# Kernel optimization log

Measured on AMD Instinct MI355X. Metric: run time of the kernel, lower is better.

## Reference

```python
"""One inference step (DEPTH layers) of a hybrid decoder trunk serving a prompt group and a sample group with shared weights.

Layer (per layer l):
  mods = SiLU(c) @ ada_w + ada_b -> 9 vectors (shift/scale/gate for 3 sub-layers)
  x = x + 1/2 * gate1 * SwiGLU1(modulate(RMSNorm(x)))                 (macaron half-step FFN)
  h = modulate(RMSNorm(x)); [u | q | k | v | g] = h @ w_in            (one combined input projection)
     pooling head group (u, 4 channel groups, causal trailing mean over 2/4/8/16 minus token,
       per-group linear map, per-channel scale)
     retention head group (q,k,v,g: 4 heads, rotary, per-head decay gamma, chunkwise recurrent,
       per-head RMS group norm, swish gate)
  x = x + gate2 * (concat(pool_out, ret_out) @ w_out)                  (one output projection)
  x = x + 1/2 * gate3 * SwiGLU2(modulate(RMSNorm(x)))                 (macaron half-step FFN)
final RMSNorm.

Inputs: x_prompt (BATCH, SEQ, D_MODEL), x_sample (DEC_BATCH, DEC_SEQ, D_MODEL),
  c_prompt (BATCH, D_MODEL), c_sample (DEC_BATCH, D_MODEL),
  state_pool (DEPTH, DEC_BATCH, POOL_BUF, POOL_WIDTH): last 15 pooling-input rows per sequence,
  state_ret (DEPTH, DEC_BATCH, RET_HEADS, RET_HEAD_DIM, RET_HEAD_DIM): retention state matrices,
  then the weights (leading DEPTH axis).
Output tuple: (y_prompt (BATCH, SEQ, D_MODEL), y_sample (DEC_BATCH, DEC_SEQ, D_MODEL),
  pool_prompt (DEPTH, BATCH, POOL_BUF, POOL_WIDTH), ret_prompt (DEPTH, BATCH, RET_HEADS, RET_HEAD_DIM, RET_HEAD_DIM),
  pool_sample (DEPTH, DEC_BATCH, POOL_BUF, POOL_WIDTH), ret_sample (DEPTH, DEC_BATCH, RET_HEADS, RET_HEAD_DIM, RET_HEAD_DIM)).
"""
import math
import jax, jax.numpy as jnp
from jax import lax

D_MODEL = 2048
BATCH = 4
SEQ = 2048
DEPTH = 1
DEC_BATCH = 128
DEC_SEQ = 4
PAST_LEN = 16384

MIX_WIDTH = D_MODEL
POOL_WIDTH = MIX_WIDTH // 2
RET_WIDTH = MIX_WIDTH - POOL_WIDTH
POOL_WINDOWS = (2, 4, 8, 16)
N_POOL_GROUPS = len(POOL_WINDOWS)
POOL_GROUP_DIM = POOL_WIDTH // N_POOL_GROUPS
POOL_BUF = max(POOL_WINDOWS) - 1
RET_HEADS = 4
RET_HEAD_DIM = RET_WIDTH // RET_HEADS
RET_CHUNK = 128
ROPE_BASE = 10000.0
D_FF = 5632
N_MOD = 9
EPS = 1e-6
IN_COLS = POOL_WIDTH + 4 * RET_WIDTH


def rmsnorm(x, gain):
    x32 = x.astype(jnp.float32)
    y = x32 * lax.rsqrt(jnp.mean(x32 * x32, axis=-1, keepdims=True) + EPS)
    return (y * gain.astype(jnp.float32)).astype(x.dtype)


def modulate(h, shift, scale):
    return h * (1 + scale[:, None, :]) + shift[:, None, :]


def swiglu(h, w_gate, w_up, w_down):
    return (jax.nn.silu(h @ w_gate) * (h @ w_up)) @ w_down


def rotary(x, pos):
    half = x.shape[-1] // 2
    inv = ROPE_BASE ** (-jnp.arange(half, dtype=jnp.float32) / half)
    ang = pos[:, None] * inv[None, :]
    cos = jnp.cos(ang)[None, :, None, :]
    sin = jnp.sin(ang)[None, :, None, :]
    x1, x2 = x[..., :half], x[..., half:]
    return jnp.concatenate([x1 * cos - x2 * sin, x2 * cos + x1 * sin], axis=-1)


def pool_mixer(u, buf, pos0, pool_w, pool_scale):
    """u: (B, T, POOL_WIDTH) new pooling inputs; buf: (B, POOL_BUF, POOL_WIDTH) previous rows."""
    B, T, _ = u.shape
    u32 = u.astype(jnp.float32)
    ue = jnp.concatenate([buf.astype(jnp.float32), u32], axis=1)
    cs = jnp.cumsum(ue, axis=1)
    cs = jnp.concatenate([jnp.zeros_like(cs[:, :1]), cs], axis=1)
    end = POOL_BUF + 1
    pos = jnp.arange(T, dtype=jnp.float32) + pos0
    parts = []
    for g, w in enumerate(POOL_WINDOWS):
        sl = slice(g * POOL_GROUP_DIM, (g + 1) * POOL_GROUP_DIM)
        wsum = cs[:, end:end + T, sl] - cs[:, end - w:end - w + T, sl]
        count = jnp.minimum(pos + 1.0, float(w))
        parts.append(wsum / count[None, :, None] - u32[:, :, sl])
    m = jnp.stack(parts, axis=2)
    out = jnp.einsum('btgc,gcd->btgd', m, pool_w.astype(jnp.float32)).reshape(B, T, POOL_WIDTH)
    out = out * pool_scale.astype(jnp.float32)
    new_buf = ue[:, -POOL_BUF:]
    return out.astype(u.dtype), new_buf.astype(buf.dtype)


def retention(q, k, v, s0, pos0):
    """Chunkwise-recurrent retention. q,k,v: (B, T, RET_WIDTH); s0: (B, H, dk, dv)."""
    B, T, _ = q.shape
    C = math.gcd(T, RET_CHUNK)
    n = T // C
    pos = jnp.arange(T, dtype=jnp.float32) + pos0

    def heads(t):
        return t.astype(jnp.float32).reshape(B, T, RET_HEADS, RET_HEAD_DIM)

    qh = rotary(heads(q), pos)
    kh = rotary(heads(k), pos) * (RET_HEAD_DIM ** -0.5)
    vh = heads(v)

    def chunks(t):
        return t.reshape(B, n, C, RET_HEADS, RET_HEAD_DIM).transpose(1, 0, 3, 2, 4)

    log_g = jnp.log(1.0 - jnp.power(2.0, -5.0 - jnp.arange(RET_HEADS, dtype=jnp.float32)))
    idx = jnp.arange(C, dtype=jnp.float32)
    diff = idx[:, None] - idx[None, :]
    intra = jnp.where(diff[None] >= 0, jnp.exp(jnp.maximum(diff, 0.0)[None] * log_g[:, None, None]), 0.0)
    q_dec = jnp.exp((idx + 1.0)[None, :] * log_g[:, None])
    k_dec = jnp.exp((C - 1.0 - idx)[None, :] * log_g[:, None])
    c_dec = jnp.exp(C * log_g)

    def step(S, xs):
        qc, kc, vc = xs
        scores = jnp.einsum('bhnd,bhmd->bhnm', qc, kc) * intra[None]
        o = jnp.einsum('bhnm,bhmv->bhnv', scores, vc)
        o = o + jnp.einsum('bhnd,bhdv->bhnv', qc, S) * q_dec[None, :, :, None]
        S = S * c_dec[None, :, None, None] + jnp.einsum('bhmd,bhmv->bhdv', kc * k_dec[None, :, :, None], vc)
        return S, o

    S, o = lax.scan(step, s0.astype(jnp.float32), (chunks(qh), chunks(kh), chunks(vh)))
    o = o.transpose(1, 0, 3, 2, 4).reshape(B, T, RET_HEADS, RET_HEAD_DIM)
    o = o * lax.rsqrt(jnp.mean(o * o, axis=-1, keepdims=True) + EPS)
    return o.reshape(B, T, RET_WIDTH), S.astype(s0.dtype)


def layer(x, c, pool_buf, ret_state, pos0, lw):
    (ada_w, ada_b, norm_ffn1, ffn1_w_gate, ffn1_w_up, ffn1_w_down, norm_mix, w_in, pool_w,
     pool_scale, w_out, norm_ffn2, ffn2_w_gate, ffn2_w_up, ffn2_w_down) = lw
    mods = jax.nn.silu(c) @ ada_w + ada_b
    sh1, sc1, gt1, sh2, sc2, gt2, sh3, sc3, gt3 = jnp.split(mods, N_MOD, axis=-1)
    h = modulate(rmsnorm(x, norm_ffn1), sh1, sc1)
    x = x + 0.5 * gt1[:, None, :] * swiglu(h, ffn1_w_gate, ffn1_w_up, ffn1_w_down)
    h = modulate(rmsnorm(x, norm_mix), sh2, sc2)
    proj = h @ w_in
    u, q, k, v, g = jnp.split(proj, [POOL_WIDTH, POOL_WIDTH + RET_WIDTH, POOL_WIDTH + 2 * RET_WIDTH,
                                     POOL_WIDTH + 3 * RET_WIDTH], axis=-1)
    pool_out, new_buf = pool_mixer(u, pool_buf, pos0, pool_w, pool_scale)
    ret_out, new_state = retention(q, k, v, ret_state, pos0)
    ret_out = (jax.nn.silu(g.astype(jnp.float32)) * ret_out).astype(x.dtype)
    mix = jnp.concatenate([pool_out, ret_out], axis=-1) @ w_out
    x = x + gt2[:, None, :] * mix
    h = modulate(rmsnorm(x, norm_ffn2), sh3, sc3)
    x = x + 0.5 * gt3[:, None, :] * swiglu(h, ffn2_w_gate, ffn2_w_up, ffn2_w_down)
    return x, new_buf, new_state


def trunk(x, c, pool_state, ret_state, pos0, weights, norm_final):
    new_pool, new_ret = [], []
    for l in range(DEPTH):
        lw = tuple(w[l] for w in weights)
        x, pb, rs = layer(x, c, pool_state[l], ret_state[l], pos0, lw)
        new_pool.append(pb)
        new_ret.append(rs)
    y = rmsnorm(x, norm_final)
    return y, jnp.stack(new_pool), jnp.stack(new_ret)


def setup_inputs(seed: int = 0) -> dict:
    key = jax.random.key(seed)
    ks = jax.random.split(key, 24)
    f = jnp.float32
    D, F = D_MODEL, D_FF

    def nrm(k, shape, scale):
        return jax.random.normal(k, shape, f) * scale

    def gain(k, shape):
        return 1.0 + 0.05 * jax.random.normal(k, shape, f)

    return {
        "x_prompt": nrm(ks[0], (BATCH, SEQ, D), 1.0),
        "x_sample": nrm(ks[1], (DEC_BATCH, DEC_SEQ, D), 1.0),
        "c_prompt": nrm(ks[2], (BATCH, D), 1.0),
        "c_sample": nrm(ks[3], (DEC_BATCH, D), 1.0),
        "state_pool": nrm(ks[4], (DEPTH, DEC_BATCH, POOL_BUF, POOL_WIDTH), 1.0),
        "state_ret": nrm(ks[5], (DEPTH, DEC_BATCH, RET_HEADS, RET_HEAD_DIM, RET_HEAD_DIM), 0.5),
        "ada_w": nrm(ks[6], (DEPTH, D, N_MOD * D), 0.3 * D ** -0.5),
        "ada_b": nrm(ks[7], (DEPTH, N_MOD * D), 0.01),
        "norm_ffn1": gain(ks[8], (DEPTH, D)),
        "ffn1_w_gate": nrm(ks[9], (DEPTH, D, F), D ** -0.5),
        "ffn1_w_up": nrm(ks[10], (DEPTH, D, F), D ** -0.5),
        "ffn1_w_down": nrm(ks[11], (DEPTH, F, D), F ** -0.5),
        "norm_mix": gain(ks[12], (DEPTH, D)),
        "w_in": nrm(ks[13], (DEPTH, D, IN_COLS), D ** -0.5),
        "pool_w": nrm(ks[14], (DEPTH, N_POOL_GROUPS, POOL_GROUP_DIM, POOL_GROUP_DIM), POOL_GROUP_DIM ** -0.5),
        "pool_scale": gain(ks[15], (DEPTH, POOL_WIDTH)),
        "w_out": nrm(ks[16], (DEPTH, MIX_WIDTH, D), MIX_WIDTH ** -0.5),
        "norm_ffn2": gain(ks[17], (DEPTH, D)),
        "ffn2_w_gate": nrm(ks[18], (DEPTH, D, F), D ** -0.5),
        "ffn2_w_up": nrm(ks[19], (DEPTH, D, F), D ** -0.5),
        "ffn2_w_down": nrm(ks[20], (DEPTH, F, D), F ** -0.5),
        "norm_final": gain(ks[21], (D,)),
    }


def reference(x_prompt, x_sample, c_prompt, c_sample, state_pool, state_ret,
              ada_w, ada_b, norm_ffn1, ffn1_w_gate, ffn1_w_up, ffn1_w_down,
              norm_mix, w_in, pool_w, pool_scale, w_out,
              norm_ffn2, ffn2_w_gate, ffn2_w_up, ffn2_w_down, norm_final):
    weights = (ada_w, ada_b, norm_ffn1, ffn1_w_gate, ffn1_w_up, ffn1_w_down, norm_mix, w_in,
               pool_w, pool_scale, w_out, norm_ffn2, ffn2_w_gate, ffn2_w_up, ffn2_w_down)
    bp = x_prompt.shape[0]
    pool0 = jnp.zeros((DEPTH, bp, POOL_BUF, POOL_WIDTH), state_pool.dtype)
    ret0 = jnp.zeros((DEPTH, bp, RET_HEADS, RET_HEAD_DIM, RET_HEAD_DIM), state_ret.dtype)
    y_prompt, pool_prompt, ret_prompt = trunk(x_prompt, c_prompt, pool0, ret0, 0, weights, norm_final)
    y_sample, pool_sample, ret_sample = trunk(x_sample, c_sample, state_pool, state_ret, PAST_LEN,
                                              weights, norm_final)
    return (y_prompt, y_sample, pool_prompt, ret_prompt, pool_sample, ret_sample)
```

## Files before the change

kernel.hip:

```cpp
#include <hip/hip_runtime.h>
#include <cstdio>
#include <cstdint>
#include <cmath>

#ifndef MK_PER_PHASE
#define MK_PER_PHASE 0
#endif

constexpr int DM = 2048, DFF = 5632, SEQ = 2048, NB = 4, DB = 128, DS = 4;
constexpr int MP = NB * SEQ;
constexpr int MS = DB * DS;
constexpr int MTOK = MP + MS;
constexpr int NMODROW = NB + DB;
constexpr int NMOD = 9 * DM;
constexpr int PW = 1024, RW = 1024, HD = 256, NH = 4, CH = 128, NCH = SEQ / CH;
constexpr int INC = PW + 4 * RW;
constexpr int PAST = 16384;
constexpr float EPS = 1e-6f;
constexpr int NPOS = SEQ + DS;

constexpr size_t O_YP = 0, O_YS = (size_t)MP * DM, O_POOLP = O_YS + (size_t)MS * DM, O_RETP = O_POOLP + (size_t)NB * 15 * PW,
                 O_POOLS = O_RETP + (size_t)NB * NH * HD * HD, O_RETS = O_POOLS + (size_t)DB * 15 * PW, O_END = O_RETS + (size_t)DB * NH * HD * HD;

constexpr size_t SLAB_MINUS_X = (size_t)(568 - 210) << 20;

namespace pg8 {
#define PG8_LAS __attribute__((address_space(3)))
typedef unsigned short bf16_t;
typedef short bf16x8 __attribute__((ext_vector_type(8)));
typedef float f32x4 __attribute__((ext_vector_type(4)));
typedef unsigned u32x4 __attribute__((ext_vector_type(4)));
typedef unsigned u32x2 __attribute__((ext_vector_type(2)));
constexpr int BM = 256, BK = 64, HALF = 128, HTB = HALF * BK * 2  , STAGE_BYTES = 8 * HTB, NXCD = 8, WGM = 8;

__host__ __device__ __forceinline__ int lds_byte(int r, int c) { const int st = (r >> 4) * 2 + (c >> 5), rr = r & 15, cc = c & 31, ob = rr * 64 + cc * 2; return st * 1024 + (ob ^ (((ob >> 9) & 1) << 5)); }
__host__ __device__ __forceinline__ void stage_rc(int b, int& R, int& C) { const int st = b / 1024, sb = b % 1024, swz = sb ^ (((sb >> 9) & 1) << 5); R = (st >> 1) * 16 + swz / 64; C = (st & 1) * 32 + (swz % 64) / 2; }
__host__ __device__ __forceinline__ int perm32(int rho) { const int n = rho >> 4, i = rho & 15; return 8 * (i >> 2) + 4 * n + (i & 3); }

struct Unit { int pm, pn, kp; };
struct Gemm { const bf16_t* A; const bf16_t* Bt; int lda, ldb, K, acol, kpiece, wscale; };

struct StaticOrder {
    int nM, nN, nwg, G, c;
    __host__ __device__ __forceinline__ void init(int M, int N, int G_, int c_) { nM = M / BM; nN = N / BM; nwg = nM * nN; G = G_; c = c_; }
    __host__ __device__ __forceinline__ bool next(int i, Unit& u) const {
        const long L = (long)i * G + c; if (L >= nwg) return false;
        int wgid = (int)L; { const int q = nwg / NXCD, r = nwg % NXCD, xcd = wgid % NXCD, off = wgid / NXCD; wgid = (xcd < r ? xcd * (q + 1) : r * (q + 1) + (xcd - r) * q) + off; }
        const int nig = WGM * nN, gid = wgid / nig, fm = gid * WGM, gsz = (nM - fm) < WGM ? (nM - fm) : WGM;
        u.pm = fm + ((wgid % nig) % gsz); u.pn = (wgid % nig) / gsz; u.kp = -1; return true;
    }
    __device__ __forceinline__ void a_ready(const Unit&) const {}
    __device__ __forceinline__ void done(const Unit&) const {}
};

struct SplitOrder {
    int nN, nfull, np, G, c;
    __host__ __device__ __forceinline__ void init(int N, int np_, int G_, int c_) { nN = N / BM; nfull = (MP / BM) * nN; np = np_; G = G_; c = c_; }
    __host__ __device__ __forceinline__ bool next(int i, Unit& u) const {
        const int L = i * G + c;
        int pm, pn, kp; bool ok = true;
        if (L < nfull) {
            int wgid = L; { const int q = nfull / NXCD, xcd = wgid % NXCD, off = wgid / NXCD; wgid = xcd * q + off; }
            const int nig = WGM * nN, gid = wgid / nig, fm = gid * WGM;
            pm = fm + ((wgid % nig) % WGM); pn = (wgid % nig) / WGM; kp = -1;
        } else {
            const int j = L - nfull; ok = j < 2 * nN * np;
            const int t = j / np; kp = j - t * np; pm = MP / BM + t / nN; pn = t % nN;
        }
        u.pm = pm; u.pn = pn; u.kp = kp; return ok;
    }
    __device__ __forceinline__ void a_ready(const Unit&) const {}
    __device__ __forceinline__ void done(const Unit&) const {}
};

__device__ __forceinline__ unsigned cvt_pk_bf16(float lo, float hi) { unsigned r; asm volatile("v_cvt_pk_bf16_f32 %0, %1, %2" : "=v"(r) : "v"(lo), "v"(hi)); return r; }
__device__ __forceinline__ float silu_f(float x) { return x * __builtin_amdgcn_rcpf(1.0f + __builtin_amdgcn_exp2f(-1.4426950408889634f * x)); }
__device__ __forceinline__ float clamp448(float x) { return __builtin_fminf(__builtin_fmaxf(x, -448.0f), 448.0f); }
__device__ __forceinline__ unsigned pk4_fp8(float a, float b, float c, float d) {
    int p = 0; p = __builtin_amdgcn_cvt_pk_fp8_f32(clamp448(a), clamp448(b), p, false); p = __builtin_amdgcn_cvt_pk_fp8_f32(clamp448(c), clamp448(d), p, true); return (unsigned)p; }
__device__ __forceinline__ int modrow_of(int row) { return row < MP ? (row >> 11) : NB + ((row - MP) >> 2); }
__device__ __forceinline__ int ptab_of(int row) { return row < MP ? (row & (SEQ - 1)) : SEQ + ((row - MP) & 3); }

struct EpiSwiglu {
    static constexpr bool PERM = true, AFTER_DRAIN = false;
    unsigned char* O;
    __device__ __forceinline__ void operator()(const f32x4 (&acc)[2][2][4][2], const Unit& u, int wr, int wc, int fr, int fq) const {
        const int row0 = u.pm * BM + wr * 64 + fr, col0 = u.pn * HALF + wc * 32 + 8 * fq;
#pragma unroll
        for (int ai = 0; ai < 2; ++ai)
#pragma unroll
            for (int m = 0; m < 4; ++m) {
                unsigned char* rowp = O + (size_t)(row0 + ai * HALF + m * 16) * DFF + col0;
                const f32x4 g0 = acc[ai][0][m][0], g1 = acc[ai][0][m][1], u0 = acc[ai][1][m][0], u1 = acc[ai][1][m][1];
                u32x2 w;
                w.x = pk4_fp8(silu_f(g0[0]) * u0[0], silu_f(g0[1]) * u0[1], silu_f(g0[2]) * u0[2], silu_f(g0[3]) * u0[3]);
                w.y = pk4_fp8(silu_f(g1[0]) * u1[0], silu_f(g1[1]) * u1[1], silu_f(g1[2]) * u1[2], silu_f(g1[3]) * u1[3]);
                *(u32x2*)rowp = w;
            }
    }
};
struct EpiResid {
    static constexpr bool PERM = false, AFTER_DRAIN = false;
    const float* baseP; const float* baseS; float* out; const float* gate; float coef;
    __device__ __forceinline__ void operator()(const f32x4 (&acc)[2][2][4][2], const Unit& u, int wr, int wc, int fr, int fq) const {
        const int row0 = u.pm * BM + wr * 64 + fr, col0 = u.pn * BM + wc * 32 + 4 * fq;
        if (u.kp < 0) {
#pragma unroll
            for (int ai = 0; ai < 2; ++ai)
#pragma unroll
                for (int m = 0; m < 4; ++m) {
                    const int row = row0 + ai * HALF + m * 16;
                    const float* bp = (row < MP ? baseP + (size_t)row * DM : baseS + (size_t)(row - MP) * DM) + col0;
                    const float* gp = gate + (size_t)modrow_of(row) * NMOD + col0;
                    float* op = out + (size_t)row * DM + col0;
#pragma unroll
                    for (int bj = 0; bj < 2; ++bj)
#pragma unroll
                        for (int n = 0; n < 2; ++n) {
                            const f32x4 bs = *(const f32x4*)(bp + bj * HALF + n * 16), gt = *(const f32x4*)(gp + bj * HALF + n * 16);
                            *(f32x4*)(op + bj * HALF + n * 16) = bs + (gt * coef) * acc[ai][bj][m][n];
                        }
                    if (m & 1) asm volatile("" ::: "memory");
                }
        } else {
#pragma unroll
            for (int ai = 0; ai < 2; ++ai)
#pragma unroll
                for (int m = 0; m < 4; ++m) {
                    const int row = row0 + ai * HALF + m * 16;
                    const float* gp = gate + (size_t)modrow_of(row) * NMOD + col0;
                    float* op = (float*)((char*)out + SLAB_MINUS_X) + ((size_t)u.kp * MS + (row - MP)) * DM + col0;
#pragma unroll
                    for (int bj = 0; bj < 2; ++bj)
#pragma unroll
                        for (int n = 0; n < 2; ++n) {
                            const f32x4 gt = *(const f32x4*)(gp + bj * HALF + n * 16);
                            *(f32x4*)(op + bj * HALF + n * 16) = (gt * coef) * acc[ai][bj][m][n];
                        }
                    if (m & 1) asm volatile("" ::: "memory");
                }
        }
    }
};
struct EpiWin {
    static constexpr bool PERM = true, AFTER_DRAIN = false;
    float* U; bf16_t* QKVG; const float* rot;
    __device__ __forceinline__ void operator()(const f32x4 (&acc)[2][2][4][2], const Unit& u, int wr, int wc, int fr, int fq) const {
        const int row0 = u.pm * BM + wr * 64 + fr, cw = wc * 32 + 8 * fq;
        if (u.pn < 4) {
#pragma unroll
            for (int ai = 0; ai < 2; ++ai)
#pragma unroll
                for (int m = 0; m < 4; ++m) {
                    float* rowp = U + (size_t)(row0 + ai * HALF + m * 16) * PW + u.pn * BM + cw;
#pragma unroll
                    for (int bj = 0; bj < 2; ++bj)
#pragma unroll
                        for (int n = 0; n < 2; ++n) *(f32x4*)(rowp + bj * HALF + 4 * n) = acc[ai][bj][m][n];
                }
        } else {
            const int t = (u.pn - 4) >> 2, hd = (u.pn - 4) & 3;
            bf16_t* dst = QKVG + (size_t)t * MTOK * RW + hd * HD + cw;
            if (t < 2) {
                const float sc = (t == 1) ? 0.0625f : 1.0f;
#pragma unroll
                for (int ai = 0; ai < 2; ++ai)
#pragma unroll
                    for (int m = 0; m < 4; ++m) {
                        const int row = row0 + ai * HALF + m * 16;
                        const float* rp = rot + ((size_t)ptab_of(row) * 128 + cw) * 2;
                        u32x4 w1, w2;
#pragma unroll
                        for (int n = 0; n < 2; ++n) {
                            const f32x4 cs0 = *(const f32x4*)(rp + 8 * n), cs1 = *(const f32x4*)(rp + 8 * n + 4);
                            const f32x4 x1 = acc[ai][0][m][n] * sc, x2 = acc[ai][1][m][n] * sc;
                            const float a0 = x1[0] * cs0[0] - x2[0] * cs0[1], b0 = x2[0] * cs0[0] + x1[0] * cs0[1];
                            const float a1 = x1[1] * cs0[2] - x2[1] * cs0[3], b1 = x2[1] * cs0[2] + x1[1] * cs0[3];
                            const float a2 = x1[2] * cs1[0] - x2[2] * cs1[1], b2 = x2[2] * cs1[0] + x1[2] * cs1[1];
                            const float a3 = x1[3] * cs1[2] - x2[3] * cs1[3], b3 = x2[3] * cs1[2] + x1[3] * cs1[3];
                            if (n == 0) { w1.x = cvt_pk_bf16(a0, a1); w1.y = cvt_pk_bf16(a2, a3); w2.x = cvt_pk_bf16(b0, b1); w2.y = cvt_pk_bf16(b2, b3); }
                            else        { w1.z = cvt_pk_bf16(a0, a1); w1.w = cvt_pk_bf16(a2, a3); w2.z = cvt_pk_bf16(b0, b1); w2.w = cvt_pk_bf16(b2, b3); }
                        }
                        bf16_t* rowp = dst + (size_t)row * RW;
                        *(u32x4*)rowp = w1; *(u32x4*)(rowp + HALF) = w2;
                    }
            } else {
#pragma unroll
                for (int ai = 0; ai < 2; ++ai)
#pragma unroll
// ... 194 lines not shown
        if (!has_next) break;
#pragma unroll
        for (int a = 0; a < 2; ++a)
#pragma unroll
            for (int b = 0; b < 2; ++b)
#pragma unroll
                for (int m = 0; m < 4; ++m)
#pragma unroll
                    for (int n = 0; n < 2; ++n) acc[a][b][m][n] = (f32x4){0.f, 0.f, 0.f, 0.f};
        cur = nxt; cA = nA; cB = nB; ++ui;
        if constexpr (ALIGN_EPI) { if (wr == 1) PG8_BAR; }
    }
    PG8_WAIT_V(0);
    if constexpr (!ALIGN_EPI) { if (wr == 0) PG8_BAR; }
    PG8_BAR;
#undef PG8_SA
#undef PG8_SB
#undef PG8_STAGE
#undef PG8_LDA
#undef PG8_LDB
#undef PG8_MMA
#undef PG8_WAIT_V
#undef PG8_WAIT_L
#undef PG8_BAR
#undef PG8_SCHED
}
}

constexpr int NWAVES = 8;
constexpr int N_PHASES = 15;
constexpr size_t MiB = 1u << 20;
constexpr size_t WS_CTL = 0, CTL_ZERO_BYTES = 64 * 1024;
constexpr size_t WS_SC = 1 * MiB;
constexpr size_t WS_ROT = 2 * MiB;
constexpr size_t WS_MODS = 5 * MiB;
constexpr size_t WS_WPOOL = 15 * MiB;
constexpr size_t WS_WOUT = 16 * MiB;
constexpr size_t WS_WIN = 24 * MiB;
constexpr size_t WS_W1 = 44 * MiB;
constexpr size_t WS_W1D = 88 * MiB;
constexpr size_t WS_W2 = 110 * MiB;
constexpr size_t WS_W2D = 154 * MiB;
constexpr size_t WS_H = 176 * MiB;
constexpr size_t WS_X = 210 * MiB;
constexpr size_t WS_ACT = 278 * MiB;
constexpr size_t WS_QKVG = WS_ACT;
constexpr size_t WS_PM = WS_ACT + 68 * MiB;
constexpr size_t WS_U = 372 * MiB;
constexpr size_t WS_MIX = 406 * MiB;
constexpr size_t WS_UT = 440 * MiB;
constexpr size_t WS_OI = 504 * MiB;
constexpr size_t WS_ST = 536 * MiB;
constexpr size_t WS_SLAB = 568 * MiB;
constexpr size_t WS_END = 612 * MiB;
static_assert(WS_SLAB - WS_X == SLAB_MINUS_X, "slab offset");
constexpr int KP_DOWN = 512, KP_OUT = 256;
constexpr float WMUL_UP = 32.0f, WMUL_DOWN = 64.0f; constexpr int WSC_UP = 0x7a7a7a7a, WSC_DOWN = 0x79797979;
static_assert(WS_SC + 160 * 2048 * 2 <= WS_ROT && WS_ROT + (size_t)NPOS * 128 * 8 <= WS_MODS && WS_MODS + (size_t)NMODROW * NMOD * 4 <= WS_WPOOL, "ws map 1");
static_assert(WS_W1 + (size_t)2 * DFF * DM * 2 <= WS_W1D && WS_W1D + (size_t)DM * DFF * 2 <= WS_W2 && WS_W2D + (size_t)DM * DFF * 2 <= WS_H, "ws map 2");
static_assert(WS_H + (size_t)MTOK * DM * 2 <= WS_X && WS_X + (size_t)MTOK * DM * 4 <= WS_ACT && WS_ACT + (size_t)MTOK * DFF * 2 <= WS_U, "ws map 3");
static_assert(WS_PM + (size_t)MTOK * PW * 2 <= WS_U && WS_U + (size_t)MTOK * PW * 4 <= WS_MIX && WS_MIX + (size_t)MTOK * DM * 2 <= WS_UT, "ws map 4");
constexpr int CW_BAR = 1024;

constexpr int RING_BYTES = 131072;
constexpr int LDSCTL_OFF = RING_BYTES, MISC_OFF = LDSCTL_OFF + 320;
constexpr int LDS_BYTES = 147456;

#define GAS __attribute__((address_space(1)))
#define LAS __attribute__((address_space(3)))
typedef unsigned short bf16;
typedef unsigned v4u __attribute__((ext_vector_type(4)));
typedef unsigned v2u __attribute__((ext_vector_type(2)));
typedef float f32x4 __attribute__((ext_vector_type(4)));
typedef float f32x16 __attribute__((ext_vector_type(16)));
typedef short bf16x8 __attribute__((ext_vector_type(8)));
typedef short bf16x4 __attribute__((ext_vector_type(4)));
typedef GAS unsigned gu32;
#define RLX_AGENT __ATOMIC_RELAXED, __HIP_MEMORY_SCOPE_AGENT
#define LDS_WAIT() asm volatile("s_waitcnt lgkmcnt(0)" ::: "memory")
#define VM_WAIT() asm volatile("s_waitcnt vmcnt(0)" ::: "memory")
__device__ __forceinline__ unsigned f2bf(float f) { unsigned u = __builtin_bit_cast(unsigned, f); return (u + 0x7fffu + ((u >> 16) & 1u)) >> 16; }
__device__ __forceinline__ unsigned pk2(float lo, float hi) { return f2bf(lo) | (f2bf(hi) << 16); }
__device__ __forceinline__ float bf2f(unsigned short v) { return __builtin_bit_cast(float, (unsigned)v << 16); }
__device__ __forceinline__ float silu1(float x) { return x / (1.0f + __expf(-x)); }

#define XB_TMO      128
#define XB_XCNT(j)  (256  + 64 * (j))
#define XB_XSUB(j)  (1280 + 64 * (j))
#define XB_XGEN(j)  (2304 + 64 * (j))
#define XB_TOP      3328
#define XB_TOPGEN   3392
#define XCD_BAR_WORDS 3456
#define XB_SPIN_CAP (1u << 20)
static_assert((CW_BAR + 2 * XCD_BAR_WORDS) * 4 <= (int)CTL_ZERO_BYTES, "barrier words inside the memset region");

__device__ __forceinline__ unsigned xb_ld(unsigned* p)              { return __hip_atomic_load(p, __ATOMIC_RELAXED, __HIP_MEMORY_SCOPE_AGENT); }
__device__ __forceinline__ unsigned xb_add(unsigned* p, unsigned v) { return __hip_atomic_fetch_add(p, v, __ATOMIC_RELAXED, __HIP_MEMORY_SCOPE_AGENT); }
__device__ __forceinline__ unsigned xb_xcc_id() { return (unsigned)__builtin_amdgcn_s_getreg((3 << 11) | 20) & 0xFu; }
#define XB_SPIN(cond, bar) do { unsigned _sp = 0; while (cond) { __builtin_amdgcn_s_sleep(1); \
    if ((++_sp & 255u) == 0u) { if (xb_ld(&(bar)[XB_TMO])) break; if (_sp > XB_SPIN_CAP) { atomicAdd(&(bar)[XB_TMO], 1u); break; } } } } while (0)

struct XcdBarrier { unsigned* bar; unsigned x; volatile LAS unsigned* st; };
__device__ __forceinline__ XcdBarrier xcd_barrier_post(unsigned* bar, volatile LAS unsigned* st) {
    XcdBarrier b; b.bar = bar; b.x = xb_xcc_id(); b.st = st;
    if (threadIdx.x == 0) (void)xb_add(&bar[XB_XCNT(b.x)], 1u);
    return b;
}
// ... 87 lines not shown
        o.z = pg8::pk4_fp8(s[8 * 33], s[9 * 33], s[10 * 33], s[11 * 33]); o.w = pg8::pk4_fp8(s[12 * 33], s[13 * 33], s[14 * 33], s[15 * 33]);
        *(GAS v4u*)(WT + (size_t)(dst_row0 + n) * ldk + k0 + 16 * c) = o; }
    LDS_WAIT(); asm volatile("" ::: "memory");
}
__device__ __forceinline__ void p0_matrix_item(const float* W, int K, int N, bf16* WT, int mode, int item, LAS float* scr, int lane) {
    const int nblk = N / 32, kb = item / nblk, nb = item % nblk, k0 = 64 * kb, n0 = 32 * nb;
    const int dst = (mode == 0) ? n0 : (256 * (n0 >> 7) + (n0 & 127) + (mode == 2 ? 128 : 0));
    p0_transpose_item(W, N, WT, K, dst, k0, n0, scr, lane);
}
__device__ __forceinline__ void p0_matrix_item8(const float* W, int K, int N, unsigned char* WT, int mode, float mul, int item, LAS float* scr, int lane) {
    const int nblk = N / 32, kb = item / nblk, nb = item % nblk, k0 = 64 * kb, n0 = 32 * nb;
    const int dst = (mode == 0) ? n0 : (256 * (n0 >> 7) + (n0 & 127) + (mode == 2 ? 128 : 0));
    p0_transpose_item8(W, N, WT, K, dst, k0, n0, mul, scr, lane);
}
__device__ __forceinline__ void p0_prologue(Frame& F, const Args& A) {
    const int flane = lane_of(F);
    LAS float* scr = (LAS float*)(F.lds + F.wave * 16384);
    const int gw = F.vcu * NWAVES + F.wave, NGW = F.G * NWAVES;
    constexpr int I_F = (DM / 64) * (DFF / 32), I_D = (DFF / 64) * (DM / 32), I_IN = (DM / 64) * (INC / 32), I_OUT = (DM / 64) * (DM / 32), I_P = (HD / 64) * (HD / 32);
    constexpr int NITEMS = 4 * I_F + 2 * I_D + I_IN + I_OUT + 4 * I_P;
    for (int it = gw; it < NITEMS; it += NGW) {
        int r = it;
        if (r < I_F) { p0_matrix_item8(INP(9), DM, DFF, WSP(unsigned char, WS_W1), 1, WMUL_UP, r, scr, flane); continue; } r -= I_F;
        if (r < I_F) { p0_matrix_item8(INP(10), DM, DFF, WSP(unsigned char, WS_W1), 2, WMUL_UP, r, scr, flane); continue; } r -= I_F;
        if (r < I_D) { p0_matrix_item8(INP(11), DFF, DM, WSP(unsigned char, WS_W1D), 0, WMUL_DOWN, r, scr, flane); continue; } r -= I_D;
        if (r < I_IN) { p0_matrix_item(INP(13), DM, INC, WSP(bf16, WS_WIN), 0, r, scr, flane); continue; } r -= I_IN;
        if (r < I_OUT) { p0_matrix_item(INP(16), DM, DM, WSP(bf16, WS_WOUT), 0, r, scr, flane); continue; } r -= I_OUT;
        if (r < 4 * I_P) { const int g = r / I_P; p0_matrix_item(INP(14) + (size_t)g * HD * HD, HD, HD, WSP(bf16, WS_WPOOL) + (size_t)g * HD * HD, 0, r % I_P, scr, flane); continue; } r -= 4 * I_P;
        if (r < I_F) { p0_matrix_item8(INP(18), DM, DFF, WSP(unsigned char, WS_W2), 1, WMUL_UP, r, scr, flane); continue; } r -= I_F;
        if (r < I_F) { p0_matrix_item8(INP(19), DM, DFF, WSP(unsigned char, WS_W2), 2, WMUL_UP, r, scr, flane); continue; } r -= I_F;
        p0_matrix_item8(INP(20), DFF, DM, WSP(unsigned char, WS_W2D), 0, WMUL_DOWN, r, scr, flane);
    }
    const int gt = F.vcu * (NWAVES * 64) + F.tid, NT = F.G * NWAVES * 64;
    for (int i = gt; i < 160 * DM / 4; i += NT) {
        const int m = (4 * i) / DM, k = (4 * i) % DM;
        f32x4 v = (f32x4){0.f, 0.f, 0.f, 0.f};
        if (m < NB) v = *(const f32x4*)(INP(2) + (size_t)m * DM + k); else if (m < NMODROW) v = *(const f32x4*)(INP(3) + (size_t)(m - NB) * DM + k);
        v2u o; o.x = pk2(silu1(v[0]), silu1(v[1])); o.y = pk2(silu1(v[2]), silu1(v[3]));
        *(GAS v2u*)(WSP(bf16, WS_SC) + ((size_t)(((k >> 4) * 5 + (m >> 5)) * 64 + ((k >> 3) & 1) * 32 + (m & 31)) * 8 + (k & 7))) = o;
    }
    for (int i = gt; i < NPOS * 128; i += NT) {
        const int p = i >> 7, fi = i & 127;
        const float pos = (float)(p < SEQ ? p : PAST + (p - SEQ));
        const float inv = (float)exp(-(double)fi * (9.210340371976184 / 128.0));
        const float ang = pos * inv;
        double s, c; sincos((double)ang, &s, &c);
        WSP(float, WS_ROT)[2 * (size_t)i] = (float)c; WSP(float, WS_ROT)[2 * (size_t)i + 1] = (float)s;
    }
}

__device__ __forceinline__ void p1_adaln(Frame& F, const Args& A) {
    const int flane = lane_of(F);
    LAS float* red = (LAS float*)F.lds;
    const int lane = flane, w = F.wave, r = lane & 31, hh = lane >> 5, sl = w & 3, kh = w >> 2;
    for (int u = F.vcu; u < NMOD / 128; u += F.G) {
        const int n0 = (4 * u + sl) * 32;
        f32x16 acc[5];
#pragma unroll
        for (int t = 0; t < 5; ++t)
#pragma unroll
            for (int i = 0; i < 16; ++i) acc[t][i] = 0.f;
        const float* Wp = INP(6) + (size_t)(1024 * kh + 8 * hh) * NMOD + n0 + r;
        const bf16* Sp = WSP(bf16, WS_SC) + ((size_t)(64 * kh) * 5 * 64 + lane) * 8;
#pragma unroll 4
        for (int s = 0; s < 64; ++s) {
            float wv[8];
#pragma unroll
            for (int j = 0; j < 8; ++j) wv[j] = Wp[(size_t)(16 * s + j) * NMOD];
            v4u au; au.x = pk2(wv[0], wv[1]); au.y = pk2(wv[2], wv[3]); au.z = pk2(wv[4], wv[5]); au.w = pk2(wv[6], wv[7]);
            const bf16x8 a = __builtin_bit_cast(bf16x8, au);
#pragma unroll
            for (int t = 0; t < 5; ++t) {
                const bf16x8 b = *(const bf16x8*)(Sp + (size_t)((s * 5 + t) * 64) * 8);
                acc[t] = __builtin_amdgcn_mfma_f32_32x32x16_bf16(a, b, acc[t], 0, 0, 0);
            }
        }
        LAS float* rs = red + sl * (160 * 33);
        if (kh == 1) {
#pragma unroll
            for (int t = 0; t < 5; ++t)
#pragma unroll
                for (int i = 0; i < 16; ++i) rs[(32 * t + r) * 33 + (i & 3) + 8 * (i >> 2) + 4 * hh] = acc[t][i];
        }
        __syncthreads();
        if (kh == 0) {
#pragma unroll
            for (int t = 0; t < 5; ++t)
#pragma unroll
                for (int i = 0; i < 16; ++i) rs[(32 * t + r) * 33 + (i & 3) + 8 * (i >> 2) + 4 * hh] += acc[t][i];
        }
        __syncthreads();
        for (int idx = F.tid; idx < NMODROW * 128; idx += NWAVES * 64) { const int m = idx >> 7, c = idx & 127;
            WSP(float, WS_MODS)[(size_t)m * NMOD + 128 * u + c] = red[(c >> 5) * (160 * 33) + m * 33 + (c & 31)] + INP(7)[128 * u + c]; }
        __syncthreads();
    }
}

template <bool OUT8>
__device__ __forceinline__ void norm_mod(Frame& F, const float* srcP, const float* srcS, const float* gain, int sub, bf16* Hd, const float* slab, int np, float* xs_out) {
    const int flane = lane_of(F);
    const int gw = F.vcu * NWAVES + F.wave, NGW = F.G * NWAVES;
    for (int mi = gw; mi < MTOK; mi += NGW) {
        const int m = (mi + MS) % MTOK;
        const float* xr = (m < MP) ? srcP + (size_t)m * DM : srcS + (size_t)(m - MP) * DM;
        const float* sh = WSP(float, WS_MODS) + (size_t)pg8::modrow_of(m) * NMOD + (size_t)(3 * sub) * DM; const float* sc = sh + DM;
        f32x4 v[8]; float ss = 0.f;
#pragma unroll
        for (int j = 0; j < 8; ++j) v[j] = *(const f32x4*)(xr + 4 * (flane + 64 * j));
        if (m >= MP && np > 0) {
            for (int p = 0; p < np; ++p) { const float* sp = slab + ((size_t)p * MS + (m - MP)) * DM;
#pragma unroll
                for (int j = 0; j < 8; ++j) v[j] += *(const f32x4*)(sp + 4 * (flane + 64 * j)); }
#pragma unroll
            for (int j = 0; j < 8; ++j) *(f32x4*)(xs_out + (size_t)(m - MP) * DM + 4 * (flane + 64 * j)) = v[j];
        }
#pragma unroll
        for (int j = 0; j < 8; ++j) ss += (v[j][0] * v[j][0] + v[j][1] * v[j][1]) + (v[j][2] * v[j][2] + v[j][3] * v[j][3]);
        const float rstd = 1.0f / sqrtf(wave_sum(ss) * (1.0f / DM) + EPS);
#pragma unroll
        for (int j = 0; j < 8; ++j) { const int k = 4 * (flane + 64 * j);
            const f32x4 g4 = *(const f32x4*)(gain + k), s4 = *(const f32x4*)(sc + k), h4 = *(const f32x4*)(sh + k);
            const f32x4 o = (v[j] * rstd) * g4 * (s4 + 1.0f) + h4;
            if (OUT8) { *(GAS unsigned*)((unsigned char*)Hd + (size_t)m * DM + k) = pg8::pk4_fp8(o[0], o[1], o[2], o[3]); }
            else { v2u pk; pk.x = pk2(o[0], o[1]); pk.y = pk2(o[2], o[3]); *(GAS v2u*)(Hd + (size_t)m * DM + k) = pk; } }
    }
}
__device__ __forceinline__ void final_norm(Frame& F, const Args& A, const float* slab, int np) {
    const int flane = lane_of(F);
    const int gw = F.vcu * NWAVES + F.wave, NGW = F.G * NWAVES;
    for (int mi = gw; mi < MTOK; mi += NGW) {
        const int m = (mi + MS) % MTOK;
        const float* xr = WSP(float, WS_X) + (size_t)m * DM;
        float* yr = F.out + ((m < MP) ? O_YP + (size_t)m * DM : O_YS + (size_t)(m - MP) * DM);
        f32x4 v[8]; float ss = 0.f;
#pragma unroll
        for (int j = 0; j < 8; ++j) v[j] = *(const f32x4*)(xr + 4 * (flane + 64 * j));
        if (m >= MP) {
            for (int p = 0; p < np; ++p) { const float* sp = slab + ((size_t)p * MS + (m - MP)) * DM;
#pragma unroll
                for (int j = 0; j < 8; ++j) v[j] += *(const f32x4*)(sp + 4 * (flane + 64 * j)); }
        }
#pragma unroll
        for (int j = 0; j < 8; ++j) ss += (v[j][0] * v[j][0] + v[j][1] * v[j][1]) + (v[j][2] * v[j][2] + v[j][3] * v[j][3]);
        const float rstd = 1.0f / sqrtf(wave_sum(ss) * (1.0f / DM) + EPS);
#pragma unroll
        for (int j = 0; j < 8; ++j) { const int k = 4 * (flane + 64 * j); const f32x4 g4 = *(const f32x4*)(INP(21) + k); *(f32x4*)(yr + k) = (v[j] * rstd) * g4; }
    }
}

#define MFMA16(a, b, c) __builtin_amdgcn_mfma_f32_16x16x32_bf16(a, b, c, 0, 0, 0)
__device__ __forceinline__ float log2_gamma(int h) { return h == 0 ? -0.045803689613124747f : h == 1 ? -0.022720076500083405f : h == 2 ? -0.011315313227834146f : -0.0056465631411130581f; }
constexpr int TP = 136;

__device__ __forceinline__ void retA_unit(Frame& F, int unit) {
    const int flane = lane_of(F);
    const int half = unit & 1, c = (unit >> 1) & 15, bh = unit >> 5, b = bh >> 2, h = bh & 3;
    const int m0 = b * SEQ + c * CH;
    const int tid = F.tid, lane = flane, w = F.wave, fr = lane & 15, fq = lane >> 4;
    LAS bf16* VT = (LAS bf16*)F.lds; LAS bf16* KT = VT + 256 * TP; LAS bf16* PP = KT + 128 * TP;
    const bf16* Qg = WSP(bf16, WS_QKVG) + (size_t)m0 * RW + h * HD;
    const bf16* Kg = Qg + (size_t)MTOK * RW; const bf16* Vg = Kg + (size_t)MTOK * RW;
    const float l2g = log2_gamma(h);
#pragma unroll 4
    for (int it = 0; it < 8; ++it) { const int idx = it * 512 + tid, tok = idx & 127, ch = idx >> 7;
        const bf16x8 v = *(const bf16x8*)(Vg + (size_t)tok * RW + ch * 8);
#pragma unroll
        for (int e = 0; e < 8; ++e) VT[(ch * 8 + e) * TP + tok] = (bf16)v[e]; }
#pragma unroll 4
    for (int it = 0; it < 4; ++it) { const int idx = it * 512 + tid, tok = idx & 127, ch = idx >> 7;
        const bf16x8 k = *(const bf16x8*)(Kg + (size_t)tok * RW + half * 128 + ch * 8);
        const float kd = __builtin_amdgcn_exp2f((float)(127 - tok) * l2g);
#pragma unroll
        for (int e = 0; e < 8; ++e) KT[(ch * 8 + e) * TP + tok] = (bf16)f2bf(bf2f((bf16)k[e]) * kd); }
    {
// ... 20 lines not shown
        f32x4 o[2][4];
#pragma unroll
        for (int j = 0; j < 2; ++j)
#pragma unroll
            for (int i = 0; i < 4; ++i) o[j][i] = (f32x4){0.f, 0.f, 0.f, 0.f};
#pragma unroll
        for (int s = 0; s < 4; ++s) {
            bf16x8 a[4];
#pragma unroll
            for (int i = 0; i < 4; ++i) a[i] = *(const LAS bf16x8*)(PP + (16 * i + fr) * TP + 32 * s + 8 * fq);
#pragma unroll
            for (int j = 0; j < 2; ++j) { const bf16x8 bb = *(const LAS bf16x8*)(VT + (16 * (2 * w + j) + fr) * TP + 32 * s + 8 * fq);
#pragma unroll
                for (int i = 0; i < 4; ++i) o[j][i] = MFMA16(a[i], bb, o[j][i]); }
        }
#pragma unroll
        for (int j = 0; j < 2; ++j)
#pragma unroll
            for (int i = 0; i < 4; ++i)
#pragma unroll
                for (int r = 0; r < 4; ++r) WSP(float, WS_OI)[(size_t)(m0 + 64 * half + 16 * i + 4 * fq + r) * RW + h * HD + 16 * (2 * w + j) + fr] = o[j][i][r];
    }
    {
        f32x4 ua[2][8];
#pragma unroll
        for (int i = 0; i < 2; ++i)
#pragma unroll
            for (int j = 0; j < 8; ++j) ua[i][j] = (f32x4){0.f, 0.f, 0.f, 0.f};
#pragma unroll
        for (int s = 0; s < 4; ++s) {
            bf16x8 a[2];
#pragma unroll
            for (int i = 0; i < 2; ++i) a[i] = *(const LAS bf16x8*)(VT + (16 * (2 * w + i) + fr) * TP + 32 * s + 8 * fq);
#pragma unroll
            for (int j = 0; j < 8; ++j) { const bf16x8 bb = *(const LAS bf16x8*)(KT + (16 * j + fr) * TP + 32 * s + 8 * fq);
#pragma unroll
                for (int i = 0; i < 2; ++i) ua[i][j] = MFMA16(a[i], bb, ua[i][j]); }
        }
        float* UTu = WSP(float, WS_UT) + (size_t)(bh * NCH + c) * HD * HD;
#pragma unroll
        for (int i = 0; i < 2; ++i)
#pragma unroll
            for (int j = 0; j < 8; ++j)
#pragma unroll
                for (int r = 0; r < 4; ++r) UTu[(size_t)(16 * (2 * w + i) + 4 * fq + r) * HD + 128 * half + 16 * j + fr] = ua[i][j][r];
    }
    __syncthreads();
}

__device__ __forceinline__ void retC_unit(Frame& F, int unit) {
    const int flane = lane_of(F);
    const int c = unit & 15, bh = unit >> 4, b = bh >> 2, h = bh & 3;
    const int m0 = b * SEQ + c * CH;
    const int lane = flane, w = F.wave, fr = lane & 15, fq = lane >> 4;
    const bf16* Qg = WSP(bf16, WS_QKVG) + (size_t)m0 * RW + h * HD;
    const bf16* Gg = Qg + (size_t)3 * MTOK * RW;
    const float l2g = log2_gamma(h);
    f32x4 acc[16];
#pragma unroll
    for (int j = 0; j < 16; ++j) acc[j] = (f32x4){0.f, 0.f, 0.f, 0.f};
    if (c > 0) {
        const bf16* STc = WSP(bf16, WS_ST) + (size_t)(bh * NCH + c) * HD * HD;
#pragma unroll 2
        for (int s = 0; s < 8; ++s) {
            const bf16x8 aa = *(const bf16x8*)(Qg + (size_t)(16 * w + fr) * RW + 32 * s + 8 * fq);
#pragma unroll
            for (int j = 0; j < 16; ++j) { const bf16x8 bb = *(const bf16x8*)(STc + (size_t)(16 * j + fr) * HD + 32 * s + 8 * fq); acc[j] = MFMA16(aa, bb, acc[j]); }
        }
    }
#pragma unroll
    for (int r = 0; r < 4; ++r) {
        const int n = 16 * w + 4 * fq + r; const size_t row = (size_t)(m0 + n);
        const float qd = __builtin_amdgcn_exp2f((float)(n + 1) * l2g);
        float ss = 0.f;
#pragma unroll
        for (int j = 0; j < 16; ++j) { const float o = WSP(float, WS_OI)[row * RW + h * HD + 16 * j + fr] + qd * acc[j][r]; acc[j][r] = o; ss += o * o; }
        ss += __shfl_xor(ss, 1); ss += __shfl_xor(ss, 2); ss += __shfl_xor(ss, 4); ss += __shfl_xor(ss, 8);
        const float rs = 1.0f / sqrtf(ss * (1.0f / HD) + EPS);
#pragma unroll
        for (int j = 0; j < 16; ++j) { const float g = bf2f(Gg[(size_t)n * RW + 16 * j + fr]); WSP(bf16, WS_MIX)[row * DM + PW + h * HD + 16 * j + fr] = (bf16)f2bf(silu1(g) * acc[j][r] * rs); }
    }
}

__device__ __forceinline__ void retS_unit(Frame& F, const Args& A, int unit) {
    const int flane = lane_of(F);
    const int b = unit >> 2, h = unit & 3, row0 = MP + 4 * b;
    const int tid = F.tid, lane = flane, w = F.wave;
    LAS float* qs = (LAS float*)F.lds; LAS float* kr = qs + 1024; LAS float* vs = kr + 1024; LAS float* red = vs + 1024; LAS float* dots = red + 8192;
    const bf16* Qg = WSP(bf16, WS_QKVG); const bf16* Kg = Qg + (size_t)MTOK * RW; const bf16* Vg = Kg + (size_t)MTOK * RW; const bf16* Gg = Vg + (size_t)MTOK * RW;
    const float l2g = log2_gamma(h);
    for (int i = tid; i < 1024; i += NWAVES * 64) { const int t = i >> 8, d = i & 255; const size_t off = (size_t)(row0 + t) * RW + h * HD + d;
        qs[i] = bf2f(Qg[off]); kr[i] = bf2f(Kg[off]); vs[i] = bf2f(Vg[off]); }
    __syncthreads();
#pragma unroll
    for (int jj = 0; jj < 2; ++jj) { const int p = 2 * w + jj, t = p >> 2, m = p & 3;
        const f32x4 a = *(const LAS f32x4*)(qs + t * 256 + 4 * lane), k4 = *(const LAS f32x4*)(kr + m * 256 + 4 * lane);
        const float d = wave_sum((a[0] * k4[0] + a[1] * k4[1]) + (a[2] * k4[2] + a[3] * k4[3]));
        if (lane == 0) dots[p] = d; }
    const f32x4* S0 = (const f32x4*)(INP(5) + (size_t)unit * HD * HD);
    f32x4* S1 = (f32x4*)(F.out + O_RETS + (size_t)unit * HD * HD);
    f32x4 v4[4], oq[4];
#pragma unroll
    for (int t = 0; t < 4; ++t) { v4[t] = *(const LAS f32x4*)(vs + t * 256 + 4 * lane); oq[t] = (f32x4){0.f, 0.f, 0.f, 0.f}; }
    const float cdec = __builtin_amdgcn_exp2f(4.0f * l2g);
    const float kd0 = __builtin_amdgcn_exp2f(3.0f * l2g), kd1 = __builtin_amdgcn_exp2f(2.0f * l2g), kd2 = __builtin_amdgcn_exp2f(l2g);
    for (int dk0 = 32 * w; dk0 < 32 * w + 32; dk0 += 8) {
        f32x4 s[8];
#pragma unroll
        for (int u = 0; u < 8; ++u) s[u] = S0[(size_t)(dk0 + u) * 64 + lane];
#pragma unroll
        for (int u = 0; u < 8; ++u) { const int dk = dk0 + u;
            const float q0 = qs[dk], q1 = qs[256 + dk], q2 = qs[512 + dk], q3 = qs[768 + dk];
            const float k0 = kr[dk] * kd0, k1 = kr[256 + dk] * kd1, k2 = kr[512 + dk] * kd2, k3 = kr[768 + dk];
            oq[0] += s[u] * q0; oq[1] += s[u] * q1; oq[2] += s[u] * q2; oq[3] += s[u] * q3;
            S1[(size_t)dk * 64 + lane] = s[u] * cdec + v4[0] * k0 + v4[1] * k1 + v4[2] * k2 + v4[3] * k3; }
    }
#pragma unroll
    for (int t = 0; t < 4; ++t) *(LAS f32x4*)(red + (w * 4 + t) * 256 + 4 * lane) = oq[t];
    __syncthreads();
    if (w < 4) {
        const int t = w;
        f32x4 o = (f32x4){0.f, 0.f, 0.f, 0.f};
#pragma unroll
        for (int ww = 0; ww < 8; ++ww) o += *(const LAS f32x4*)(red + (ww * 4 + t) * 256 + 4 * lane);
        o = o * __builtin_amdgcn_exp2f((float)(t + 1) * l2g);
#pragma unroll
        for (int m = 0; m < 4; ++m) if (m <= t) o += v4[m] * (dots[t * 4 + m] * __builtin_amdgcn_exp2f((float)(t - m) * l2g));
        const float ss = wave_sum((o[0] * o[0] + o[1] * o[1]) + (o[2] * o[2] + o[3] * o[3]));
        const float rs = 1.0f / sqrtf(ss * (1.0f / HD) + EPS);
        const size_t row = (size_t)(row0 + t);
        const v2u gp = *(const v2u*)(Gg + row * RW + h * HD + 4 * lane);
        const float g0 = bf2f((bf16)(gp.x & 0xffffu)), g1 = bf2f((bf16)(gp.x >> 16)), g2 = bf2f((bf16)(gp.y & 0xffffu)), g3 = bf2f((bf16)(gp.y >> 16));
        v2u pk; pk.x = pk2(silu1(g0) * o[0] * rs, silu1(g1) * o[1] * rs); pk.y = pk2(silu1(g2) * o[2] * rs, silu1(g3) * o[3] * rs);
        *(GAS v2u*)(WSP(bf16, WS_MIX) + row * DM + PW + h * HD + 4 * lane) = pk;
// ... 189 lines not shown
```

Baseline: 1.382 ms.

## Split adaLN K-reduction across units and stage retention state in LDS

The adaLN modulation GEMM now splits the K dimension across two work units. Each half writes to its own slab (main mods and a new MODSB buffer), and every consumer (the residual epilogues and the modulate normalisation) sums the two slabs when it reads them. This doubles the available parallelism in the adaLN phase and removes the intra-block reduction, at the cost of an extra load wherever mods are read. Separately, retC_unit stages the chunk state matrix into swizzled LDS, keeps the Q fragments in registers, and swaps the MFMA operand roles so that the epilogue reads, writes and gates four contiguous columns per lane with vector loads and stores.

```diff
diff --git a/kernel.hip b/kernel.hip
--- a/kernel.hip
+++ b/kernel.hip
@@ -23,6 +23,7 @@
                  O_POOLS = O_RETP + (size_t)NB * NH * HD * HD, O_RETS = O_POOLS + (size_t)DB * 15 * PW, O_END = O_RETS + (size_t)DB * NH * HD * HD;
 
 constexpr size_t SLAB_MINUS_X = (size_t)(568 - 210) << 20;
+constexpr size_t MODSB_DELTA = ((size_t)(612 - 5) << 20) / 4;
 
 namespace pg8 {
 #define PG8_LAS __attribute__((address_space(3)))
@@ -117,7 +118,7 @@
                     for (int bj = 0; bj < 2; ++bj)
 #pragma unroll
                         for (int n = 0; n < 2; ++n) {
-                            const f32x4 bs = *(const f32x4*)(bp + bj * HALF + n * 16), gt = *(const f32x4*)(gp + bj * HALF + n * 16);
+                            const f32x4 bs = *(const f32x4*)(bp + bj * HALF + n * 16), gt = *(const f32x4*)(gp + bj * HALF + n * 16) + *(const f32x4*)(gp + MODSB_DELTA + bj * HALF + n * 16);
                             *(f32x4*)(op + bj * HALF + n * 16) = bs + (gt * coef) * acc[ai][bj][m][n];
                         }
                     if (m & 1) asm volatile("" ::: "memory");
@@ -134,7 +135,7 @@
                     for (int bj = 0; bj < 2; ++bj)
 #pragma unroll
                         for (int n = 0; n < 2; ++n) {
-                            const f32x4 gt = *(const f32x4*)(gp + bj * HALF + n * 16);
+                            const f32x4 gt = *(const f32x4*)(gp + bj * HALF + n * 16) + *(const f32x4*)(gp + MODSB_DELTA + bj * HALF + n * 16);
                             *(f32x4*)(op + bj * HALF + n * 16) = (gt * coef) * acc[ai][bj][m][n];
                         }
                     if (m & 1) asm volatile("" ::: "memory");
@@ -435,7 +436,9 @@
 constexpr size_t WS_OI = 504 * MiB;
 constexpr size_t WS_ST = 536 * MiB;
 constexpr size_t WS_SLAB = 568 * MiB;
-constexpr size_t WS_END = 612 * MiB;
+constexpr size_t WS_MODSB = 612 * MiB;
+constexpr size_t WS_END = 622 * MiB;
+static_assert((WS_MODSB - WS_MODS) / 4 == MODSB_DELTA, "mods slab offset");
 static_assert(WS_SLAB - WS_X == SLAB_MINUS_X, "slab offset");
 constexpr int KP_DOWN = 512, KP_OUT = 256;
 constexpr float WMUL_UP = 32.0f, WMUL_DOWN = 64.0f; constexpr int WSC_UP = 0x7a7a7a7a, WSC_DOWN = 0x79797979;
@@ -629,9 +632,9 @@
 __device__ __forceinline__ void p1_adaln(Frame& F, const Args& A) {
     const int flane = lane_of(F);
     LAS float* red = (LAS float*)F.lds;
-    const int lane = flane, w = F.wave, r = lane & 31, hh = lane >> 5, sl = w & 3, kh = w >> 2;
-    for (int u = F.vcu; u < NMOD / 128; u += F.G) {
-        const int n0 = (4 * u + sl) * 32;
+    const int lane = flane, w = F.wave, r = lane & 31, hh = lane >> 5;
+    for (int u = F.vcu; u < 2 * (NMOD / 256); u += F.G) {
+        const int cg = u >> 1, kh = u & 1, n0 = (8 * cg + w) * 32;
         f32x16 acc[5];
 #pragma unroll
         for (int t = 0; t < 5; ++t)
@@ -652,24 +655,20 @@
                 acc[t] = __builtin_amdgcn_mfma_f32_32x32x16_bf16(a, b, acc[t], 0, 0, 0);
             }
         }
-        LAS float* rs = red + sl * (160 * 33);
-        if (kh == 1) {
-#pragma unroll
-            for (int t = 0; t < 5; ++t)
-#pragma unroll
-                for (int i = 0; i < 16; ++i) rs[(32 * t + r) * 33 + (i & 3) + 8 * (i >> 2) + 4 * hh] = acc[t][i];
-        }
-        __syncthreads();
-        if (kh == 0) {
-#pragma unroll
-            for (int t = 0; t < 5; ++t)
-#pragma unroll
-                for (int i = 0; i < 16; ++i) rs[(32 * t + r) * 33 + (i & 3) + 8 * (i >> 2) + 4 * hh] += acc[t][i];
-        }
-        __syncthreads();
-        for (int idx = F.tid; idx < NMODROW * 128; idx += NWAVES * 64) { const int m = idx >> 7, c = idx & 127;
-            WSP(float, WS_MODS)[(size_t)m * NMOD + 128 * u + c] = red[(c >> 5) * (160 * 33) + m * 33 + (c & 31)] + INP(7)[128 * u + c]; }
-        __syncthreads();
+        float* dst = WSP(float, WS_MODS) + (kh ? MODSB_DELTA : (size_t)0);
+#pragma unroll
+        for (int pass = 0; pass < 2; ++pass) {
+            if ((w >> 2) == pass) { LAS float* rs = red + (w & 3) * (160 * 33);
+#pragma unroll
+                for (int t = 0; t < 5; ++t)
+#pragma unroll
+                    for (int i = 0; i < 16; ++i) rs[(32 * t + r) * 33 + (i & 3) + 8 * (i >> 2) + 4 * hh] = acc[t][i]; }
+            __syncthreads();
+            const int c0 = 256 * cg + 128 * pass;
+            for (int idx = F.tid; idx < NMODROW * 128; idx += NWAVES * 64) { const int m = idx >> 7, c = idx & 127;
+                dst[(size_t)m * NMOD + c0 + c] = red[(c >> 5) * (160 * 33) + m * 33 + (c & 31)] + (kh ? 0.f : INP(7)[c0 + c]); }
+            __syncthreads();
+        }
     }
 }
 
@@ -696,7 +695,7 @@
         const float rstd = 1.0f / sqrtf(wave_sum(ss) * (1.0f / DM) + EPS);
 #pragma unroll
         for (int j = 0; j < 8; ++j) { const int k = 4 * (flane + 64 * j);
-            const f32x4 g4 = *(const f32x4*)(gain + k), s4 = *(const f32x4*)(sc + k), h4 = *(const f32x4*)(sh + k);
+            const f32x4 g4 = *(const f32x4*)(gain + k), s4 = *(const f32x4*)(sc + k) + *(const f32x4*)(sc + MODSB_DELTA + k), h4 = *(const f32x4*)(sh + k) + *(const f32x4*)(sh + MODSB_DELTA + k);
             const f32x4 o = (v[j] * rstd) * g4 * (s4 + 1.0f) + h4;
             if (OUT8) { *(GAS unsigned*)((unsigned char*)Hd + (size_t)m * DM + k) = pg8::pk4_fp8(o[0], o[1], o[2], o[3]); }
             else { v2u pk; pk.x = pk2(o[0], o[1]); pk.y = pk2(o[2], o[3]); *(GAS v2u*)(Hd + (size_t)m * DM + k) = pk; } }
@@ -823,7 +822,7 @@
     const int flane = lane_of(F);
     const int c = unit & 15, bh = unit >> 4, b = bh >> 2, h = bh & 3;
     const int m0 = b * SEQ + c * CH;
-    const int lane = flane, w = F.wave, fr = lane & 15, fq = lane >> 4;
+    const int tid = F.tid, lane = flane, w = F.wave, fr = lane & 15, fq = lane >> 4;
     const bf16* Qg = WSP(bf16, WS_QKVG) + (size_t)m0 * RW + h * HD;
     const bf16* Gg = Qg + (size_t)3 * MTOK * RW;
     const float l2g = log2_gamma(h);
@@ -832,25 +831,42 @@
     for (int j = 0; j < 16; ++j) acc[j] = (f32x4){0.f, 0.f, 0.f, 0.f};
     if (c > 0) {
         const bf16* STc = WSP(bf16, WS_ST) + (size_t)(bh * NCH + c) * HD * HD;
-#pragma unroll 2
+        {
+            v4u st[16];
+#pragma unroll
+            for (int it = 0; it < 16; ++it) st[it] = *(const v4u*)(STc + (size_t)(it * 512 + tid) * 8);
+#pragma unroll
+            for (int it = 0; it < 16; ++it) { const int idx = it * 512 + tid, row = idx >> 5, ch = idx & 31;
+                *(LAS v4u*)(F.lds + row * 512 + ((ch ^ (row & 15)) * 16)) = st[it]; }
+        }
+        bf16x8 qf[8];
+#pragma unroll
+        for (int s = 0; s < 8; ++s) qf[s] = *(const bf16x8*)(Qg + (size_t)(16 * w + fr) * RW + 32 * s + 8 * fq);
+        __syncthreads();
+#pragma unroll
         for (int s = 0; s < 8; ++s) {
-            const bf16x8 aa = *(const bf16x8*)(Qg + (size_t)(16 * w + fr) * RW + 32 * s + 8 * fq);
-#pragma unroll
-            for (int j = 0; j < 16; ++j) { const bf16x8 bb = *(const bf16x8*)(STc + (size_t)(16 * j + fr) * HD + 32 * s + 8 * fq); acc[j] = MFMA16(aa, bb, acc[j]); }
-        }
-    }
-#pragma unroll
-    for (int r = 0; r < 4; ++r) {
-        const int n = 16 * w + 4 * fq + r; const size_t row = (size_t)(m0 + n);
+#pragma unroll
+            for (int j = 0; j < 16; ++j) { const bf16x8 aa = *(const LAS bf16x8*)(F.lds + (16 * j + fr) * 512 + (((4 * s + fq) ^ fr) * 16)); acc[j] = MFMA16(aa, qf[s], acc[j]); }
+        }
+    }
+    {
+        const int n = 16 * w + fr; const size_t row = (size_t)(m0 + n);
         const float qd = __builtin_amdgcn_exp2f((float)(n + 1) * l2g);
+        const float* oip = WSP(float, WS_OI) + row * RW + h * HD + 4 * fq;
         float ss = 0.f;
 #pragma unroll
-        for (int j = 0; j < 16; ++j) { const float o = WSP(float, WS_OI)[row * RW + h * HD + 16 * j + fr] + qd * acc[j][r]; acc[j][r] = o; ss += o * o; }
-        ss += __shfl_xor(ss, 1); ss += __shfl_xor(ss, 2); ss += __shfl_xor(ss, 4); ss += __shfl_xor(ss, 8);
+        for (int j = 0; j < 16; ++j) { const f32x4 o = *(const f32x4*)(oip + 16 * j) + acc[j] * qd; acc[j] = o; ss += (o[0] * o[0] + o[1] * o[1]) + (o[2] * o[2] + o[3] * o[3]); }
+        ss += __shfl_xor(ss, 16); ss += __shfl_xor(ss, 32);
         const float rs = 1.0f / sqrtf(ss * (1.0f / HD) + EPS);
-#pragma unroll
-        for (int j = 0; j < 16; ++j) { const float g = bf2f(Gg[(size_t)n * RW + 16 * j + fr]); WSP(bf16, WS_MIX)[row * DM + PW + h * HD + 16 * j + fr] = (bf16)f2bf(silu1(g) * acc[j][r] * rs); }
-    }
+        const bf16* gp = Gg + (size_t)n * RW + 4 * fq;
+        bf16* mp = WSP(bf16, WS_MIX) + row * DM + PW + h * HD + 4 * fq;
+#pragma unroll
+        for (int j = 0; j < 16; ++j) { const v2u gv = *(const v2u*)(gp + 16 * j);
+            const float g0 = bf2f((bf16)(gv.x & 0xffffu)), g1 = bf2f((bf16)(gv.x >> 16)), g2 = bf2f((bf16)(gv.y & 0xffffu)), g3 = bf2f((bf16)(gv.y >> 16));
+            v2u pk; pk.x = pk2(silu1(g0) * acc[j][0] * rs, silu1(g1) * acc[j][1] * rs); pk.y = pk2(silu1(g2) * acc[j][2] * rs, silu1(g3) * acc[j][3] * rs);
+            *(GAS v2u*)(mp + 16 * j) = pk; }
+    }
+    __syncthreads();
 }
 
 __device__ __forceinline__ void retS_unit(Frame& F, const Args& A, int unit) {
```

Measured after the change: 1.361 ms. Within noise of the previous version (-1.5%).
